# Kernel tuning notes

Measured on AMD Instinct MI355X. Metric: run time of the kernel, lower is better.

Reference implementation:

```python
import math
import jax, jax.numpy as jnp
from jax import lax
import numpy as np

D_MODEL = 1024
BATCH = 8
SEQ = 4096
DEPTH = 2

GRID_W = 64
CTX_LEN = 256
EPS = 1e-6

GLA_HEADS = 4
GLA_DK = D_MODEL // 16
GLA_DV = D_MODEL // 8
GLA_QK = GLA_HEADS * GLA_DK
GLA_V = GLA_HEADS * GLA_DV
GLA_RANK = 16
GLA_TAU = 16.0
GLA_CHUNK = 16

GDN_HEADS = 4
GDN_DK = D_MODEL // 8
GDN_DV = D_MODEL // 8
GDN_QK = GDN_HEADS * GDN_DK
GDN_V = GDN_HEADS * GDN_DV
GDN_CONV_DIM = 2 * GDN_QK + GDN_V
CONV_W = 3
GDN_CHUNK = 64

D_MIX = GLA_V + GDN_V
D_FF = 4 * D_MODEL
PROJ_WIDTHS = (GLA_QK, GLA_QK, GLA_V, GLA_V, GLA_RANK, GDN_CONV_DIM, GDN_V, 2 * GDN_HEADS, 2 * GDN_HEADS)
PROJ_DIM = GLA_QK * 2 + GLA_V * 2 + GLA_RANK + GDN_CONV_DIM + GDN_V + 4 * GDN_HEADS


def rmsnorm(x, g):
    xf = x.astype(jnp.float32)
    y = xf * lax.rsqrt(jnp.mean(xf * xf, axis=-1, keepdims=True) + EPS)
    return (y * g.astype(jnp.float32)).astype(x.dtype)


def l2norm(x):
    return x * lax.rsqrt(jnp.sum(x * x, axis=-1, keepdims=True) + EPS)


def _heads(u, n_heads):
    B, T, _ = u.shape
    return u.reshape(B, T, n_heads, -1).transpose(0, 2, 1, 3)


def short_conv(u, w, rows):
    B, T, C = u.shape
    if rows is not None:
        u = u.reshape(B, rows, GRID_W, C)
    pad = CONV_W // 2
    up = jnp.pad(u, [(0, 0)] * (u.ndim - 2) + [(pad, pad), (0, 0)])
    L = u.shape[-2]
    y = sum(w[i] * up[..., i:i + L, :] for i in range(CONV_W))
    return y.reshape(B, T, C)


def gla_chunked(q, k, v, log_a, S0):
    B, H, T, DK = q.shape
    DV = v.shape[-1]
    C = GLA_CHUNK
    N = T // C
    q = q.reshape(B, H, N, C, DK)
    k = k.reshape(B, H, N, C, DK)
    v = v.reshape(B, H, N, C, DV)
    b = jnp.cumsum(log_a.reshape(B, H, N, C, DK), axis=3)
    b_last = b[:, :, :, -1:, :]
    causal = jnp.tril(jnp.ones((C, C), dtype=bool))[:, :, None]
    diff = b[:, :, :, :, None, :] - b[:, :, :, None, :, :]
    decay = jnp.exp(jnp.where(causal, diff, -jnp.inf))
    scores = jnp.sum(q[:, :, :, :, None, :] * k[:, :, :, None, :, :] * decay, axis=-1)
    intra = jnp.einsum('bhnij,bhnje->bhnie', scores, v)
    dS = jnp.einsum('bhnjd,bhnje->bhnde', k * jnp.exp(b_last - b), v)
    a_chunk = jnp.exp(b_last[:, :, :, 0, :])

    def step(S, inp):
        a_n, dS_n = inp
        return a_n[..., None] * S + dS_n, S

    S_fin, S_prev = lax.scan(step, S0, (jnp.moveaxis(a_chunk, 2, 0), jnp.moveaxis(dS, 2, 0)))
    S_prev = jnp.moveaxis(S_prev, 0, 2)
    inter = jnp.einsum('bhnid,bhnde->bhnie', q * jnp.exp(b), S_prev)
    return (intra + inter).reshape(B, H, T, DV), S_fin


def gdn_chunked(q, k, v, log_alpha, beta, S0):
    B, H, T, DK = q.shape
    DV = v.shape[-1]
    C = GDN_CHUNK
    N = T // C
    q = q.reshape(B, H, N, C, DK)
    k = k.reshape(B, H, N, C, DK)
    v = v.reshape(B, H, N, C, DV)
    beta = beta.reshape(B, H, N, C)
    g = jnp.cumsum(log_alpha.reshape(B, H, N, C), axis=-1)
    g_last = g[..., -1:]
    strict = jnp.tril(jnp.ones((C, C), dtype=bool), -1)
    incl = jnp.tril(jnp.ones((C, C), dtype=bool))
    gdiff = g[..., :, None] - g[..., None, :]
    kk = jnp.einsum('bhnid,bhnjd->bhnij', k, k)
    L = jnp.where(strict, beta[..., :, None] * kk * jnp.exp(jnp.where(strict, gdiff, 0.0)), 0.0)
    A = jnp.eye(C, dtype=L.dtype) + L
    U = lax.linalg.triangular_solve(A, beta[..., None] * v, left_side=True, lower=True, unit_diagonal=True)
    W = lax.linalg.triangular_solve(A, (beta * jnp.exp(g))[..., None] * k, left_side=True, lower=True,
                                    unit_diagonal=True)
    qk = jnp.einsum('bhnid,bhnjd->bhnij', q, k)
    Aqk = jnp.where(incl, qk * jnp.exp(jnp.where(incl, gdiff, 0.0)), 0.0)
    q_dec = q * jnp.exp(g)[..., None]
    k_dec = k * jnp.exp(g_last - g)[..., None]
    a_chunk = jnp.exp(g_last[..., 0])

    def step(S, inp):
        U_n, W_n, Aqk_n, qd_n, kd_n, a_n = inp
        delta = U_n - jnp.einsum('bhcd,bhde->bhce', W_n, S)
        o = jnp.einsum('bhcd,bhde->bhce', qd_n, S) + jnp.einsum('bhij,bhje->bhie', Aqk_n, delta)
        S_new = a_n[..., None, None] * S + jnp.einsum('bhcd,bhce->bhde', kd_n, delta)
        return S_new, o

    xs = tuple(jnp.moveaxis(t, 2, 0) for t in (U, W, Aqk, q_dec, k_dec, a_chunk))
    S_fin, o = lax.scan(step, S0, xs)
    return jnp.moveaxis(o, 0, 2).reshape(B, H, T, DV), S_fin


def prepare_mixers(h, w_in, w_lr, b_lr, conv_w, a_log, dt_bias, rows):
    f32 = jnp.float32
    B, T, _ = h.shape
    p = h @ w_in
    splits = np.cumsum(PROJ_WIDTHS)[:-1].tolist()
    q_a, k_a, v_a, g_a, r_a, qkv_b, g_b, a_b, beta_b = jnp.split(p, splits, axis=-1)
    gla_q = _heads(q_a.astype(f32), GLA_HEADS) * GLA_DK ** -0.5
    gla_k = _heads(k_a.astype(f32), GLA_HEADS)
    gla_v = _heads(v_a.astype(f32), GLA_HEADS)
    lr = jnp.einsum('btr,zrk->zbtk', r_a, w_lr) + b_lr[:, None, None, :]
    gla_log_a = (jax.nn.log_sigmoid(lr.astype(f32)) / GLA_TAU)
    gla_log_a = gla_log_a.reshape(2, B, T, GLA_HEADS, GLA_DK).transpose(0, 1, 3, 2, 4)
    qkv = jax.nn.silu(short_conv(qkv_b, conv_w, rows)).astype(f32)
    q_b, k_b, v_b = jnp.split(qkv, [GDN_QK, 2 * GDN_QK], axis=-1)
    gdn_q = l2norm(_heads(q_b, GDN_HEADS)) * GDN_DK ** -0.5
    gdn_k = l2norm(_heads(k_b, GDN_HEADS))
    gdn_v = _heads(v_b, GDN_HEADS)
    a = a_b.astype(f32).reshape(B, T, 2, GDN_HEADS)
    log_alpha = -jnp.exp(a_log.astype(f32)) * jax.nn.softplus(a + dt_bias.astype(f32))
    gdn_log_alpha = log_alpha.transpose(2, 0, 3, 1)
    gdn_beta = jax.nn.sigmoid(beta_b.astype(f32).reshape(B, T, 2, GDN_HEADS)).transpose(2, 0, 3, 1)
    return dict(gla_q=gla_q, gla_k=gla_k, gla_v=gla_v, gla_log_a=gla_log_a, gla_g=g_a.astype(f32),
                gdn_q=gdn_q, gdn_k=gdn_k, gdn_v=gdn_v, gdn_log_alpha=gdn_log_alpha, gdn_beta=gdn_beta,
                gdn_g=g_b.astype(f32))


def run_mixers(p, init):
    B = p['gla_q'].shape[0]
    if init is None:
        zg = jnp.zeros((B, GLA_HEADS, GLA_DK, GLA_DV), jnp.float32)
        zd = jnp.zeros((B, GDN_HEADS, GDN_DK, GDN_DV), jnp.float32)
        init = (zg, zg, zd, zd)
    o_gla, o_gdn, fin_gla, fin_gdn = 0.0, 0.0, [], []
    for d in range(2):
        f = (lambda u: jnp.flip(u, axis=2)) if d == 1 else (lambda u: u)
        oa, sa = gla_chunked(f(p['gla_q']), f(p['gla_k']), f(p['gla_v']), f(p['gla_log_a'][d]), init[d])
        ob, sb = gdn_chunked(f(p['gdn_q']), f(p['gdn_k']), f(p['gdn_v']), f(p['gdn_log_alpha'][d]),
                             f(p['gdn_beta'][d]), init[2 + d])
        o_gla = o_gla + f(oa)
        o_gdn = o_gdn + f(ob)
        fin_gla.append(sa)
        fin_gdn.append(sb)
    return o_gla, o_gdn, (fin_gla[0], fin_gla[1], fin_gdn[0], fin_gdn[1])


def merge_heads(o_gla, o_gdn, p, gla_norm_g, gdn_norm_g, w_out, dtype):
    B, _, T, _ = o_gla.shape
    ya = rmsnorm(o_gla, gla_norm_g).transpose(0, 2, 1, 3).reshape(B, T, GLA_V) * jax.nn.silu(p['gla_g'])
    yb = rmsnorm(o_gdn, gdn_norm_g).transpose(0, 2, 1, 3).reshape(B, T, GDN_V) * jax.nn.silu(p['gdn_g'])
    return jnp.concatenate([ya, yb], axis=-1).astype(dtype) @ w_out


def sq_relu_mlp(h, w1, w2):
    return jnp.square(jax.nn.relu(h @ w1)) @ w2


def setup_inputs(seed: int = 0) -> dict:
    key = jax.random.key(seed)
    ks = jax.random.split(key, 20)
    f32 = jnp.float32

    def nrm(k, shape, scale):
        return jax.random.normal(k, shape, f32) * scale

    x = nrm(ks[0], (BATCH, SEQ, D_MODEL), 1.0)
    c = nrm(ks[1], (BATCH, D_MODEL), 1.0)
    ctx = nrm(ks[2], (BATCH, CTX_LEN, D_MODEL), 1.0)
    c_ctx = nrm(ks[3], (D_MODEL,), 1.0)
    w_ada = nrm(ks[4], (DEPTH, D_MODEL, 6 * D_MODEL), 0.5 * D_MODEL ** -0.5)
    b_ada = nrm(ks[5], (DEPTH, 6 * D_MODEL), 0.01)
    norm1_g = 1.0 + nrm(ks[6], (DEPTH, D_MODEL), 0.02)
    norm2_g = 1.0 + nrm(ks[7], (DEPTH, D_MODEL), 0.02)
    w_in = nrm(ks[8], (DEPTH, D_MODEL, PROJ_DIM), D_MODEL ** -0.5)
    gla_w_lr = nrm(ks[9], (DEPTH, 2, GLA_RANK, GLA_QK), GLA_RANK ** -0.5)
    gla_b_lr = nrm(ks[10], (DEPTH, 2, GLA_QK), 0.1)
    gdn_conv_w = nrm(ks[11], (DEPTH, CONV_W, GDN_CONV_DIM), CONV_W ** -0.5)
    gdn_a_log = jnp.log(jax.random.uniform(ks[12], (DEPTH, 2, GDN_HEADS), f32, 1.0, 16.0))
    dt = jnp.exp(jax.random.uniform(ks[13], (DEPTH, 2, GDN_HEADS), f32, math.log(1e-3), math.log(1e-1)))
    gdn_dt_bias = dt + jnp.log(-jnp.expm1(-dt))
    gla_norm_g = 1.0 + nrm(ks[14], (DEPTH, GLA_DV), 0.02)
    gdn_norm_g = 1.0 + nrm(ks[15], (DEPTH, GDN_DV), 0.02)
    w_out = nrm(ks[16], (DEPTH, D_MIX, D_MODEL), D_MIX ** -0.5)
    w_ff1 = nrm(ks[17], (DEPTH, D_MODEL, D_FF), D_MODEL ** -0.5)
    w_ff2 = nrm(ks[18], (DEPTH, D_FF, D_MODEL), D_FF ** -0.5)
    final_norm_g = 1.0 + nrm(ks[19], (D_MODEL,), 0.02)
    return {"x": x, "c": c, "ctx": ctx, "c_ctx": c_ctx, "w_ada": w_ada, "b_ada": b_ada,
            "norm1_g": norm1_g, "norm2_g": norm2_g, "w_in": w_in, "gla_w_lr": gla_w_lr,
            "gla_b_lr": gla_b_lr, "gdn_conv_w": gdn_conv_w, "gdn_a_log": gdn_a_log,
            "gdn_dt_bias": gdn_dt_bias, "gla_norm_g": gla_norm_g, "gdn_norm_g": gdn_norm_g,
            "w_out": w_out, "w_ff1": w_ff1, "w_ff2": w_ff2, "final_norm_g": final_norm_g}


def reference(x, c, ctx, c_ctx, w_ada, b_ada, norm1_g, norm2_g, w_in, gla_w_lr, gla_b_lr, gdn_conv_w,
              gdn_a_log, gdn_dt_bias, gla_norm_g, gdn_norm_g, w_out, w_ff1, w_ff2, final_norm_g):
    B, T, _ = x.shape
    rows = T // GRID_W
    xc = ctx
    silu_c = jax.nn.silu(c)
    silu_cc = jax.nn.silu(c_ctx)
    for l in range(DEPTH):
        last = l == DEPTH - 1
        mod_x = (silu_c @ w_ada[l] + b_ada[l])[:, None, :]
        mod_c = silu_cc @ w_ada[l] + b_ada[l]
        sh1x, sc1x, gt1x, sh2x, sc2x, gt2x = jnp.split(mod_x, 6, axis=-1)
        sh1c, sc1c, gt1c, sh2c, sc2c, gt2c = jnp.split(mod_c, 6, axis=-1)
        hx = rmsnorm(x, norm1_g[l]) * (1.0 + sc1x) + sh1x
        hc = rmsnorm(xc, norm1_g[l]) * (1.0 + sc1c) + sh1c
        args = (w_in[l], gla_w_lr[l], gla_b_lr[l], gdn_conv_w[l], gdn_a_log[l], gdn_dt_bias[l])
        p_c = prepare_mixers(hc, *args, None)
# ... rest of the reference not shown
```

## Files before the change

### kernel.hip

```cpp
#ifndef EMU
#include <hip/hip_runtime.h>
#include <hip/hip_cooperative_groups.h>
#include <cstdio>
#include <cstdint>
namespace cg = cooperative_groups;
typedef short bf16x8 __attribute__((ext_vector_type(8)));
typedef short s16x4 __attribute__((ext_vector_type(4)));
typedef float f32x4 __attribute__((ext_vector_type(4)));
typedef float f32x2 __attribute__((ext_vector_type(2)));
typedef unsigned u32x4 __attribute__((ext_vector_type(4)));
typedef unsigned u32x2 __attribute__((ext_vector_type(2)));
#define LAS __attribute__((address_space(3)))
#define DEV __device__ __forceinline__
#define MDEV __device__ __forceinline__
#else
#define LAS
#define DEV static inline __attribute__((always_inline))
#define MDEV inline __attribute__((always_inline))
#endif
typedef unsigned short bf16_t;

#ifndef CFG_BATCH
#define CFG_BATCH 8
#define CFG_SEQ 4096
// ... 101 lines not shown
DEV unsigned pk2(float lo, float hi) { const f32x2 f = {lo, hi}; return __builtin_bit_cast(unsigned, __builtin_convertvector(f, hwbf16x2)); }
#else
DEV unsigned pk2(float lo, float hi) { return f2bf(lo) | (f2bf(hi) << 16); }
#endif
DEV float bf2f(unsigned short s) { return __builtin_bit_cast(float, (unsigned)s << 16); }
DEV float bflo(unsigned u) { return __builtin_bit_cast(float, u << 16); }
DEV float bfhi(unsigned u) { return __builtin_bit_cast(float, u & 0xffff0000u); }
DEV float silu_f(float x) { return x * frcp(1.f + fexp(-x)); }
DEV float sigmoid_f(float x) { return frcp(1.f + fexp(-x)); }
DEV float logsigmoid_f(float x) { return fminf(x, 0.f) - flog(1.f + fexp(-fabsf(x))); }
DEV float softplus_f(float x) { return fmaxf(x, 0.f) + log1pf(fexp(-fabsf(x))); }
DEV float wave_sum(float v) {
#pragma unroll
    for (int o = 1; o < 64; o <<= 1) v += wshfl_xor(v, o);
    return v;
}
DEV int mod_of_row(int row) { return row < RL ? row / SEQ : NB; }
DEV int win_src_col(int n) {
    if (n < 1536) return n;
    if (n < 3584) return n + 16;
    if (n < 3600) return n - 3584 + 1536;
    if (n < 3616) return n;
    return -1;
}

#define PROF_B(t)
#define PROF_E(t)
struct Params {
    const float *x, *c, *ctx, *c_ctx, *w_ada, *b_ada, *norm1_g, *norm2_g, *w_in, *gla_w_lr, *gla_b_lr, *gdn_conv_w, *gdn_a_log, *gdn_dt_bias,
        *gla_norm_g, *gdn_norm_g, *w_out, *w_ff1, *w_ff2, *final_norm_g;
    float* out; unsigned char* ws;
};

template <class VecFn, class ColFn>
DEV void gemv_item(LAS unsigned char* lds, VecFn vecfn, const float* W, int ldw, ColFn colfn, int n0, const float* bias, float* out, int ldo) {
    LAS float* vec = (LAS float*)lds;
    LAS float* red = (LAS float*)(lds + NMOD * D * 4);
    const int tid = tidx(), wave = tid >> 6, lane = tid & 63;
    static_assert((NMOD * D) % NT == 0, "vec staging");
    { float tmp[NMOD * D / NT];
#pragma unroll
      for (int u = 0; u < NMOD * D / NT; ++u) { const int i = tid + u * NT; tmp[u] = vecfn(i / D, i % D); }
#pragma unroll
      for (int u = 0; u < NMOD * D / NT; ++u) vec[tid + u * NT] = tmp[u]; }
    block_sync();
    const int sc = colfn(n0 + lane);
    float acc[NMOD];
#pragma unroll
    for (int b = 0; b < NMOD; ++b) acc[b] = 0.f;
    const int k0 = wave * (D / 8);
    const float* wp = W + (sc >= 0 ? sc : 0);
    const float wm = sc >= 0 ? 1.f : 0.f;
#pragma unroll 1
    for (int k = k0; k < k0 + D / 8; k += 32) {
        float w[32];
#pragma unroll
        for (int u = 0; u < 32; ++u) w[u] = wp[(size_t)(k + u) * ldw];
#pragma unroll
        for (int u = 0; u < 32; ++u) { const float wv = w[u] * wm;
#pragma unroll
            for (int b = 0; b < NMOD; ++b) acc[b] += vec[b * D + k + u] * wv; }
    }
#pragma unroll
    for (int b = 0; b < NMOD; ++b) red[(wave * NMOD + b) * 64 + lane] = acc[b];
    block_sync();
    for (int i = tid; i < NMOD * 64; i += NT) {
        const int b = i >> 6, ln = i & 63; float s = 0.f;
#pragma unroll
        for (int w = 0; w < 8; ++w) s += red[(w * NMOD + b) * 64 + ln];
        const int sc2 = colfn(n0 + ln);
        if (bias && sc2 >= 0) s += bias[sc2];
        out[(size_t)b * ldo + n0 + ln] = s;
    }
    block_sync();
}
template <class ColFn>
DEV void transpose_item(const float* W, int K, int ldw, bf16_t* WT, int nblk, ColFn colfn, LAS float* scr, int item, int lane) {
    const int kb = item / nblk, nb = item % nblk, k0 = 64 * kb, n0 = 64 * nb;
    const int c4 = lane & 15, kr = lane >> 4;
    const int sc = colfn(n0 + 4 * c4);
    { f32x4 tv[16]; const float* wp = W + (sc >= 0 ? sc : 0); const float wm = sc >= 0 ? 1.f : 0.f;
#pragma unroll
      for (int i = 0; i < 16; ++i) tv[i] = *(const f32x4*)(wp + (size_t)(k0 + kr + 4 * i) * ldw);
#pragma unroll
      for (int i = 0; i < 16; ++i) { LAS float* d = scr + (kr + 4 * i) * 65 + 4 * c4; const f32x4 v = tv[i] * wm; d[0] = v[0]; d[1] = v[1]; d[2] = v[2]; d[3] = v[3]; } }
    wave_sync();
    const int c = lane & 7;
#pragma unroll
    for (int j = 0; j < 8; ++j) { const int n = (lane >> 3) + 8 * j; const LAS float* sp = scr + (8 * c) * 65 + n;
        u32x4 o; o.x = pk2(sp[0 * 65], sp[1 * 65]); o.y = pk2(sp[2 * 65], sp[3 * 65]); o.z = pk2(sp[4 * 65], sp[5 * 65]); o.w = pk2(sp[6 * 65], sp[7 * 65]);
        *(u32x4*)(WT + (size_t)(n0 + n) * K + k0 + 8 * c) = o; }
    wave_sync();
}
struct ColId { MDEV int operator()(int n) const { return n; } };
struct ColWin { MDEV int operator()(int n) const { return win_src_col(n); } };

DEV void convert_weights(const Params& P, LAS unsigned char* lds, int vb, int nvb, int layer_set) {
    const int tid = tidx(), wave = tid >> 6, lane = tid & 63;
    LAS float* scr = (LAS float*)(lds + wave * 16896);
    const int gw = vb * NWAVE + wave, NGW = nvb * NWAVE;
    constexpr int I_IN = (D / 64) * (NP / 64), I_OUT = (D / 64) * (D / 64), I_F1 = (D / 64) * (FF / 64), I_F2 = (FF / 64) * (D / 64);
    bf16_t* win0 = (bf16_t*)(P.ws + WS_WIN); bf16_t* win1 = (bf16_t*)(P.ws + WS_WIN + WIN_BYTES);
    bf16_t* wout = (bf16_t*)(P.ws + WS_WOUT); bf16_t* wff1 = (bf16_t*)(P.ws + WS_WFF1); bf16_t* wff2 = (bf16_t*)(P.ws + WS_WFF2);
    const int l = layer_set;
    const int nitems = (l == 0 ? 2 * I_IN : 0) + I_OUT + I_F1 + I_F2;
    for (int it = gw; it < nitems; it += NGW) {
        int r = it;
        if (l == 0) {
            if (r < I_IN) { transpose_item(P.w_in, D, NPROJ, win0, NP / 64, ColWin(), scr, r, lane); continue; } r -= I_IN;
            if (r < I_IN) { transpose_item(P.w_in + (size_t)D * NPROJ, D, NPROJ, win1, NP / 64, ColWin(), scr, r, lane); continue; } r -= I_IN;
        }
        if (r < I_OUT) { transpose_item(P.w_out + (size_t)l * D * D, D, D, wout, D / 64, ColId(), scr, r, lane); continue; } r -= I_OUT;
        if (r < I_F1) { transpose_item(P.w_ff1 + (size_t)l * D * FF, D, FF, wff1, FF / 64, ColId(), scr, r, lane); continue; } r -= I_F1;
        transpose_item(P.w_ff2 + (size_t)l * FF * D, FF, D, wff2, D / 64, ColId(), scr, r, lane);
    }
}

DEV void phase0a(const Params& P, LAS unsigned char* lds, int vb, int nvb) {
    const int tid = tidx();
    { float* ss = (float*)(P.ws + WS_SUMSQ); for (size_t i = (size_t)vb * NT + tid; i < (size_t)5 * ROWS; i += (size_t)nvb * NT) ss[i] = 0.f; }
    float* MOD = (float*)(P.ws + WS_MOD);
    constexpr int NBLK = 6 * D / 64;
    for (int it = vb; it < 2 * NBLK; it += nvb) {
        const int l = it / NBLK, nb = it % NBLK;
        auto vf = [&](int b, int k) { const float v = b < NB ? P.c[(size_t)b * D + k] : P.c_ctx[k]; return silu_f(v); };
        gemv_item(lds, vf, P.w_ada + (size_t)l * D * 6 * D, 6 * D, ColId(), nb * 64, P.b_ada + (size_t)l * 6 * D, MOD + (size_t)l * NMOD * 6 * D, 6 * D);
    }
    block_sync();
    convert_weights(P, lds, vb, nvb, 0);
}

DEV void phase0b(const Params& P, LAS unsigned char* lds, int vb, int nvb) {
    const int tid = tidx(), wave = tid >> 6, lane = tid & 63;
    const float* MOD = (const float*)(P.ws + WS_MOD);
    { float* GS = (float*)(P.ws + WS_GS);
      for (int i = vb * NT + tid; i < 2 * 2 * NMOD * D; i += nvb * NT) {
          const int k = i % D, b = (i / D) % NMOD, wh = (i / (D * NMOD)) & 1, l = i / (D * NMOD * 2);
          const float g = (wh ? P.norm2_g : P.norm1_g)[l * D + k];
          GS[i] = g * (1.f + MOD[((size_t)l * NMOD + b) * 6 * D + (wh ? 4 : 1) * D + k]);
      } }
    constexpr int NB1 = NP / 64, NB2 = FF / 64;
    for (int it = vb; it < 2 * (NB1 + NB2); it += nvb) {
        const int l = it / (NB1 + NB2), r = it % (NB1 + NB2);
        if (r < NB1) {
            auto vf = [&](int b, int k) { return MOD[((size_t)l * NMOD + b) * 6 * D + 0 * D + k]; };
            gemv_item(lds, vf, P.w_in + (size_t)l * D * NPROJ, NPROJ, ColWin(), r * 64, nullptr, (float*)(P.ws + WS_SHW1) + (size_t)l * NMOD * NP, NP);
        } else {
            auto vf = [&](int b, int k) { return MOD[((size_t)l * NMOD + b) * 6 * D + 3 * D + k]; };
            gemv_item(lds, vf, P.w_ff1 + (size_t)l * D * FF, FF, ColId(), (r - NB1) * 64, nullptr, (float*)(P.ws + WS_SHW2) + (size_t)l * NMOD * FF, FF);
        }
    }
    bf16_t* A = (bf16_t*)(P.ws + T_A); float* ss = (float*)(P.ws + WS_SUMSQ);
    for (int row0 = 2 * (vb * NWAVE + wave); row0 < ROWS; row0 += 2 * nvb * NWAVE) {
        f32x4 v[2][4]; const float* scp[2];
#pragma unroll
        for (int u = 0; u < 2; ++u) { const int row = row0 + u; const int b9 = mod_of_row(row);
            const float* xr = row < RL ? P.x + (size_t)row * D : P.ctx + (size_t)(row - RL) * D;
            scp[u] = MOD + (size_t)b9 * 6 * D + 1 * D;
#pragma unroll
            for (int j = 0; j < 4; ++j) v[u][j] = *(const f32x4*)(xr + 4 * (64 * j + lane)); }
#pragma unroll
        for (int u = 0; u < 2; ++u) { const int row = row0 + u; float s = 0.f;
#pragma unroll
            for (int j = 0; j < 4; ++j) {
                const int col = 4 * (64 * j + lane);
                const f32x4 x = v[u][j]; const f32x4 g = *(const f32x4*)(P.norm1_g + col); const f32x4 c = *(const f32x4*)(scp[u] + col);
                s += (x[0] * x[0] + x[1] * x[1]) + (x[2] * x[2] + x[3] * x[3]);
                u32x2 o; o.x = pk2(x[0] * g[0] * (1.f + c[0]), x[1] * g[1] * (1.f + c[1])); o.y = pk2(x[2] * g[2] * (1.f + c[2]), x[3] * g[3] * (1.f + c[3]));
                *(u32x2*)(A + (size_t)row * D + col) = o;
            }
            s = wave_sum(s);
            if (lane == 0) ss[row] = s; }
    }
}

namespace pg8 {
constexpr int BM = 256, BK = 64, HALF = 128, HTB = HALF * BK * 2, STAGE_BYTES = 8 * HTB, NXCD = 8, WGM = 8;
DEV int lds_byte(int r, int c) { const int st = (r >> 4) * 2 + (c >> 5), rr = r & 15, cc = c & 31, ob = rr * 64 + cc * 2; return st * 1024 + (ob ^ (((ob >> 9) & 1) << 5)); }
DEV void stage_rc(int b, int& R, int& C) { const int st = b / 1024, sb = b % 1024, swz = sb ^ (((sb >> 9) & 1) << 5); R = (st >> 1) * 16 + swz / 64; C = (st & 1) * 32 + (swz % 64) / 2; }
DEV int perm32(int rho) { const int n = rho >> 4, i = rho & 15; return 8 * (i >> 2) + 4 * n + (i & 3); }
struct Unit { int pm, pn; };
struct Gemm { const bf16_t* A; const bf16_t* Bt; int M, N, K; };
struct StaticOrder {
    int nM, nN, nwg, G, c;
    MDEV void init(int M, int N, int G_, int c_) { nM = M / BM; nN = N / BM; nwg = nM * nN; G = G_; c = c_; }
    MDEV void tile_of(long L, Unit& u) const {
        int wgid = (int)L; { const int q = nwg / NXCD, r = nwg % NXCD, xcd = wgid % NXCD, off = wgid / NXCD; wgid = (xcd < r ? xcd * (q + 1) : r * (q + 1) + (xcd - r) * q) + off; }
        const int nig = WGM * nN, gid = wgid / nig, fm = gid * WGM, gsz = (nM - fm) < WGM ? (nM - fm) : WGM;
        u.pm = fm + ((wgid % nig) % gsz); u.pn = (wgid % nig) / gsz;
    }
    MDEV bool next(int i, Unit& u) const { const long L = (long)i * G + c; if (L >= nwg) return false; tile_of(L, u); return true; }
};
struct SegOrder {
    StaticOrder so; int pm0, l0, lstride, lcount;
    MDEV void init(int pm0_, int npm, int N, int l0_, int lstride_, int lcount_) { so.init(npm * BM, N, 1, 0); pm0 = pm0_; l0 = l0_; lstride = lstride_; lcount = lcount_; }
    MDEV bool next(int i, Unit& u) const { if (i >= lcount) return false; const long L = (long)l0 + (long)i * lstride; if (L >= so.nwg) return false; so.tile_of(L, u); u.pm += pm0; return true; }
};
#ifndef EMU
DEV unsigned cvt_pk_bf16(float lo, float hi) { return pk2(lo, hi); }
DEV void glds16(const void* g, LAS unsigned char* l) { __builtin_amdgcn_global_load_lds((const unsigned*)g, (LAS unsigned*)l, 16, 0, 0); }
#define PG8_WAIT_V(n) asm volatile("s_waitcnt vmcnt(" #n ")" ::: "memory")
#define PG8_WAIT_L(n) asm volatile("s_waitcnt lgkmcnt(" #n ")" ::: "memory")
#define PG8_BAR __builtin_amdgcn_s_barrier()
#define PG8_SCHED __builtin_amdgcn_sched_barrier(0)
#define PG8_PRIO(x) __builtin_amdgcn_s_setprio(x)
#else
DEV unsigned cvt_pk_bf16(float lo, float hi) { return pk2(lo, hi); }
DEV void glds16(const void* g, unsigned char* l) { memcpy(l + (threadIdx.x & 63) * 16, g, 16); }
#define PG8_WAIT_V(n)
#define PG8_WAIT_L(n)
#define PG8_BAR emu_syncthreads()
#define PG8_SCHED
#define PG8_PRIO(x)
#endif

template <class Epi, class Sched>
DEV void gemm_phase(LAS unsigned char* lds, const Gemm g, const Sched& S, const Epi& E) {
    const int tid = tidx(), wid = uniform_i(tid >> 6), lane = tid & 63, wr = wid >> 2, wc = wid & 3, fr = lane & 15, fq = lane >> 4;
    const int K = g.K, nt = K / BK;
    unsigned voffA[2], voffB[2];
#pragma unroll
    for (int i = 0; i < 2; ++i) { int R, C; stage_rc(tid * 16 + i * 8192, R, C); const int Rb = Epi::PERM ? ((R & ~31) + perm32(R & 31)) : R;
        voffA[i] = (unsigned)(R * K + C) * 2u; voffB[i] = (unsigned)(Rb * K + C) * 2u; }
    const size_t kstep = (size_t)(BK * 2);
    const size_t hstep = (size_t)HALF * K * 2;
// ... 369 lines not shown
                    const float xv = W[m * 64 + 16 * nt + fr];
                    const float bvv = (16 * nt + fr <= m) ? xv : 0.f;
                    acc = mfma4f32(av, bvv, acc);
                }
                wave_sync();
#pragma unroll
                for (int r = 0; r < 4; ++r) W[(16 * bk + 4 * fq + r) * 64 + 16 * nt + fr] = acc[r];
            }
            wave_sync();
        }
        float v[16];
#pragma unroll
        for (int r = 0; r < 16; ++r) { const float a = (bk > 0 && lane < 16 * bk) ? W[(16 * bk + r) * 64 + lane] : 0.f; v[r] = ((16 * bk + r == lane) ? 1.f : 0.f) - a; }
#pragma unroll
        for (int rp = 0; rp < 15; ++rp) {
            const float xp = v[rp];
            const LAS float* lrow = W + (16 * bk + rp) * 64 + 16 * bk;
#pragma unroll
            for (int q4 = (rp + 1) / 4; q4 < 4; ++q4) { const f32x4 lv = *(const LAS f32x4*)(lrow + 4 * q4);
#pragma unroll
                for (int e = 0; e < 4; ++e) if (4 * q4 + e > rp) v[4 * q4 + e] -= lv[e] * xp; }
        }
        wave_sync();
#pragma unroll
        for (int r = 0; r < 16; ++r) if (lane <= 16 * bk + r) W[(16 * bk + r) * 64 + lane] = v[r];
        wave_sync();
    }
    float x[64];
#pragma unroll
    for (int i = 0; i < 64; ++i) x[i] = lane <= i ? W[i * 64 + lane] : 0.f;
    wave_sync();
#pragma unroll
    for (int i = 0; i < 64; ++i) { const int ni = dir ? 63 - i : i; *(LAS bf16_t*)(slot + (ni * 64 + nj) * 2) = (bf16_t)f2bf(x[i]); }
    wave_sync();
#pragma unroll 1
    for (int q = 0; q < 8; ++q) { const int off = (lane + 64 * q) * 16; *(u32x4*)(item + off) = *(const LAS u32x4*)(slot + off); }
    wave_sync();
}
constexpr int PREP_CW = 0, PREP_SLOT0 = 18432, PREP_SLOT_STRIDE = 17408;
constexpr size_t CTL_QUEUE_OFS = 20480;
DEV int queue_pull(const Params& P, int inst, int vb, int first, int total, int lane) {
    unsigned* head = (unsigned*)(P.ws + WS_CTL + CTL_QUEUE_OFS + (size_t)(inst * 8 + (vb & 7)) * 256);
    unsigned k = 0;
#ifndef EMU
    if (lane == 0) k = __hip_atomic_fetch_add(head, 1u, __ATOMIC_RELAXED, __HIP_MEMORY_SCOPE_AGENT);
    k = (unsigned)__builtin_amdgcn_readfirstlane((int)k);
#else
    if (lane == 0) k = __atomic_fetch_add(head, 1u, __ATOMIC_SEQ_CST);
    k = __builtin_bit_cast(unsigned, wshfl(__builtin_bit_cast(float, k), 0));
#endif
    const long u = (long)first + (vb & 7) + 8l * k;
    return u < total ? (int)u : -1;
}
DEV void phase_prep_a(const Params& P, LAS unsigned char* lds, int l, int vb, int nvb) {
    const int tid = tidx(), wave = uniform_i(tid >> 6), lane = tid & 63;
    LAS float* cwl = (LAS float*)(lds + PREP_CW);
    { float tmp[9];
#pragma unroll
      for (int u = 0; u < 9; ++u) tmp[u] = P.gdn_conv_w[(size_t)l * 3 * 1536 + tid + u * NT];
#pragma unroll
      for (int u = 0; u < 9; ++u) cwl[tid + u * NT] = tmp[u]; }
    block_sync();
#pragma unroll 1
    for (int it = vb * NWAVE + wave; it >= 0 && it < NCH * 12; it = queue_pull(P, 2 * l, vb, nvb * NWAVE, NCH * 12, lane)) { const int part = it % 3, gh = it / 3; gdn_conv_unit(P, cwl, l, gh >> 2, gh & 3, part, opaque_i(lane)); }
    block_sync();
    if (l == 1) convert_weights(P, lds, vb, nvb, 1);
}
DEV void phase_prep_b(const Params& P, LAS unsigned char* lds, int l, int vb, int nvb) {
    const int tid = tidx(), wave = uniform_i(tid >> 6), lane = tid & 63;
    LAS unsigned char* slot = lds + wave * PREP_SLOT_STRIDE;
#pragma unroll 1
    for (int it = vb * NWAVE + wave; it >= 0 && it < NCH * 8; it = queue_pull(P, 2 * l + 1, vb, nvb * NWAVE, NCH * 8, lane)) gdn_mat_unit(P, slot, (LAS float*)(slot + 16384), l, it >> 3, (it >> 1) & 3, it & 1, opaque_i(lane));
    block_sync();
}

DEV int swz128(int row, int chunk16) { return row * 128 + (((chunk16) ^ ((row >> 1) & 7)) << 4); }
DEV bf16x8 pack_bf8(const f32x4& a, const f32x4& b) {
    u32x4 w; w.x = pk2(a[0], a[1]); w.y = pk2(a[2], a[3]); w.z = pk2(b[0], b[1]); w.w = pk2(b[2], b[3]); return __builtin_bit_cast(bf16x8, w);
}
DEV bf16x8 join_s4(const s16x4& a, const s16x4& b) { return (bf16x8){a[0], a[1], a[2], a[3], b[0], b[1], b[2], b[3]}; }
DEV bf16x8 afrag_pi256(const LAS unsigned char* tile, int row, int s, int fq) {
    const u32x2 lo = *(const LAS u32x2*)(tile + swz256(row, 4 * s + (fq >> 1)) + (fq & 1) * 8);
    const u32x2 hi = *(const LAS u32x2*)(tile + swz256(row, 4 * s + 2 + (fq >> 1)) + (fq & 1) * 8);
    return __builtin_bit_cast(bf16x8, (u32x4){lo.x, lo.y, hi.x, hi.y});
}
DEV bf16x8 afrag_pi128(const LAS unsigned char* tile, int row, int s, int fq) {
    const u32x2 lo = *(const LAS u32x2*)(tile + swz128(row, 4 * s + (fq >> 1)) + (fq & 1) * 8);
    const u32x2 hi = *(const LAS u32x2*)(tile + swz128(row, 4 * s + 2 + (fq >> 1)) + (fq & 1) * 8);
    return __builtin_bit_cast(bf16x8, (u32x4){lo.x, lo.y, hi.x, hi.y});
}
constexpr int GDN_ITEMS = NB * 16, GLA_ITEMS = NB * 8;
constexpr int GB_K = 0, GB_Q = 16384, GB_T = 32768, GB_AQ = 40960, GB_V = 49152, GB_SC = 57344, GB_SIZE = 58368;

DEV void gdn_chunk_of_step(int b, int dir, int s, int& gc) {
    if (s < NCC) { const int c = dir ? NCC - 1 - s : s; gc = RL / 64 + b * NCC + c; }
    else { const int c2 = s - NCC; const int c = dir ? NCL - 1 - c2 : c2; gc = b * NCL + c; }
}
DEV void gdn_issue_loads(const Params& P, LAS unsigned char* buf, int lw, int lane, int gc, int h, int dir, int dvh);
DEV void gdn_issue_loads(const Params& P, LAS unsigned char* buf, int lw, int lane, int gc, int h, int dir, int dvh) {
    const int row0 = gc * 64;
    const unsigned char* item = P.ws + T_TAQK + (size_t)((gc * 4 + h) * 2 + dir) * TAQK_ITEM;
#pragma unroll
    for (int jj = 0; jj < 4; ++jj) { const int j = 4 * jj + lw, r = 4 * j + (lane >> 4), ch = (lane & 15) ^ (r & 15);
        const bf16_t* rp = gdn_qkvn_row(P.ws, row0 + r) + h * 128 + ch * 8;
        pg8::glds16(rp, buf + GB_Q + 1024 * j); pg8::glds16(rp + 512, buf + GB_K + 1024 * j); }
#pragma unroll
    for (int jj = 0; jj < 2; ++jj) { const int j = 4 * jj + lw, r = 8 * j + (lane >> 3), pos = lane & 7, ch = pos ^ ((r >> 1) & 7);
        pg8::glds16(item + (r * 64 + ch * 8) * 2, buf + GB_T + 1024 * j); pg8::glds16(item + 8192 + (r * 64 + ch * 8) * 2, buf + GB_AQ + 1024 * j);
        pg8::glds16(gdn_qkvn_row(P.ws, row0 + r) + 1024 + h * 128 + dvh * 64 + pos * 8, buf + GB_V + 1024 * j); }
    if (lw == 0) pg8::glds16(item + 16384 + lane * 16, buf + GB_SC);
}
DEV void gdn_scan_item(const Params& P, LAS unsigned char* lds, int item, bool ctx_out) {
    const int tid = tidx(), wave = uniform_i(tid >> 6), lane0 = tid & 63;
    const int b = item % NB, rest = item / NB, h = rest >> 2, dir = (rest >> 1) & 1, dvh = rest & 1;
    constexpr int NS = NCC + NCL;
    const bool loader = wave >= 4; const int lw = wave - 4;
    int gc;
    if (loader) { gdn_chunk_of_step(b, dir, 0, gc); gdn_issue_loads(P, lds, lw, lane0, gc, h, dir, dvh); }
    f32x4 S[8];
#pragma unroll
    for (int i = 0; i < 8; ++i) S[i] = (f32x4){0.f, 0.f, 0.f, 0.f};
    if (loader) VM_DRAIN();
    RAW_BAR();
    for (int s = 0; s < NS; ++s) {
        LAS unsigned char* buf = lds + (s & 1) * GB_SIZE;
        if (loader) {
            if (s + 1 < NS) { gdn_chunk_of_step(b, dir, s + 1, gc); gdn_issue_loads(P, lds + ((s + 1) & 1) * GB_SIZE, lw, opaque_i(lane0), gc, h, dir, dvh); }
        } else {
            gdn_chunk_of_step(b, dir, s, gc);
            const int row0 = gc * 64, n0 = 16 * wave;
            const int lane = opaque_i(lane0), fr = lane & 15, fq = lane >> 4;
            const LAS float* SC = (const LAS float*)(buf + GB_SC);
            bf16x8 Sb[4];
#pragma unroll
            for (int k = 0; k < 4; ++k) Sb[k] = pack_bf8(S[2 * k], S[2 * k + 1]);
            f32x4 rr[4];
            { bf16x8 Af[4][4];
#pragma unroll
              for (int mt = 0; mt < 4; ++mt)
#pragma unroll
                for (int k = 0; k < 4; ++k) Af[mt][k] = afrag_pi256(buf + GB_K, 16 * mt + fr, k, fq);
              f32x4 acc[4];
#pragma unroll
              for (int mt = 0; mt < 4; ++mt) acc[mt] = (f32x4){0.f, 0.f, 0.f, 0.f};
// ... 223 lines not shown
                for (int k = 0; k < 2; ++k) { const int row = 32 * k + 8 * fq + ((lane >> 2) & 3), ch = 4 * cw + 2 * nt + ((lane & 3) >> 1), off = (lane & 1) * 8;
                    Vb[nt][k] = join_s4(lds_tr16(VT + swz256(row, ch) + off), lds_tr16(VT + swz256(row + 4, ch) + off)); }
#pragma unroll
            for (int nt = 0; nt < 2; ++nt)
#pragma unroll
                for (int k = 0; k < 2; ++k) { const f32x4 e0 = *(const LAS f32x4*)(VEC + 32 * k + 4 * fq), e1 = *(const LAS f32x4*)(VEC + 32 * k + 16 + 4 * fq);
                    Sb[nt][k] = pack_bf8(S[2 * k][nt] * e0, S[2 * k + 1][nt] * e1); }
            if (ctx_out || row0 < RL) {
                LAS unsigned char* ost = lds + GL_OST + cw * 4096;
                f32x4 oacc[4][2];
#pragma unroll
                for (int it = 0; it < 4; ++it) {
                    const bf16x8 pf0 = *(const LAS bf16x8*)(lds + GL_P + swz128(16 * it + fr, fq)), pf1 = *(const LAS bf16x8*)(lds + GL_P + swz128(16 * it + fr, 4 + fq));
                    const bf16x8 qp0 = afrag_pi128(QT, 16 * it + fr, 0, fq), qp1 = afrag_pi128(QT, 16 * it + fr, 1, fq);
#pragma unroll
                    for (int nt = 0; nt < 2; ++nt) { f32x4 a = {0.f, 0.f, 0.f, 0.f};
                        a = mfma16(pf0, Vb[nt][0], a); a = mfma16(pf1, Vb[nt][1], a); a = mfma16(qp0, Sb[nt][0], a); a = mfma16(qp1, Sb[nt][1], a);
                        oacc[it][nt] = a; }
                }
#pragma unroll
                for (int it = 0; it < 4; ++it)
#pragma unroll
                    for (int nt = 0; nt < 2; ++nt)
#pragma unroll
                        for (int j = 0; j < 4; ++j) *(LAS bf16_t*)(ost + (16 * it + 4 * fq + j) * 64 + (16 * nt + fr) * 2) = (bf16_t)f2bf(oacc[it][nt][j]);
                wave_sync();
                bf16_t* og = (bf16_t*)(P.ws + T_OGLA) + ((size_t)dir * ROWS + row0) * 512 + h * 128 + 32 * cw;
#pragma unroll
                for (int i = 0; i < 4; ++i) { const int c = lane + 64 * i, row = c >> 2, q4 = c & 3;
                    *(u32x4*)(og + (size_t)row * 512 + q4 * 8) = *(const LAS u32x4*)(ost + row * 64 + q4 * 16); }
            }
#pragma unroll
            for (int dkt = 0; dkt < 4; ++dkt) {
                bf16x8 kt[2];
#pragma unroll
                for (int k = 0; k < 2; ++k) { const int row = 32 * k + 8 * fq + ((lane >> 2) & 3), ch = 2 * dkt + ((lane & 3) >> 1), off = (lane & 1) * 8;
                    kt[k] = join_s4(lds_tr16(KT + swz128(row, ch) + off), lds_tr16(KT + swz128(row + 4, ch) + off)); }
                const f32x4 ac = *(const LAS f32x4*)(VEC + 128 + 16 * dkt + 4 * fq), el = *(const LAS f32x4*)(VEC + 64 + 16 * dkt + 4 * fq);
#pragma unroll
                for (int nt = 0; nt < 2; ++nt) { f32x4 a = {0.f, 0.f, 0.f, 0.f};
                    a = mfma16(kt[0], Vb[nt][0], a); a = mfma16(kt[1], Vb[nt][1], a);
                    S[dkt][nt] = S[dkt][nt] * ac + a * el; }
            }
            LGKM_DRAIN(); PROF_B(21); RAW_BAR(); PROF_E(21);
        }
    }
    VM_DRAIN(); block_sync();
}
DEV void phase_scan(const Params& P, LAS unsigned char* lds, int l, int vb, int nvb) {
    const bool ctx_out = (l == 0);
    for (int it = vb; it < GDN_ITEMS + GLA_ITEMS; it += nvb) {
        if (it < GDN_ITEMS) gdn_scan_item(P, lds, it, ctx_out); else gla_scan_item(P, lds, l, it - GDN_ITEMS, ctx_out);
    }
}

DEV void phase_merge(const Params& P, int l, int vb, int nvb) {
    const int tid = tidx(), wave = tid >> 6, lane = tid & 63;
    const int nrows = l == 1 ? M_LAST : ROWS;
    const bool gdn = lane >= 32; const int c0 = 16 * (lane & 31);
    const bf16_t* O = (const bf16_t*)(P.ws + (gdn ? T_OGDN : T_OGLA));
    float ngv[16];
    { const float* ng = (gdn ? P.gdn_norm_g : P.gla_norm_g) + l * 128 + (c0 & 127);
#pragma unroll
      for (int c = 0; c < 16; ++c) ngv[c] = ng[c]; }
    constexpr int RPI = 2;
    for (int rowb = RPI * (vb * NWAVE + wave); rowb < nrows; rowb += RPI * nvb * NWAVE) {
        u32x4 av[RPI][2], bv[RPI][2], gv[RPI][2];
#pragma unroll
        for (int u = 0; u < RPI; ++u) { const int row = rowb + u < nrows ? rowb + u : nrows - 1;
            const bf16_t* gp = (const bf16_t*)(P.ws + T_PG) + (size_t)row * 1024 + 16 * lane;
#pragma unroll
            for (int e = 0; e < 2; ++e) { av[u][e] = *(const u32x4*)(O + (size_t)row * 512 + c0 + 8 * e); bv[u][e] = *(const u32x4*)(O + ((size_t)ROWS + row) * 512 + c0 + 8 * e); gv[u][e] = *(const u32x4*)(gp + 8 * e); } }
#pragma unroll
        for (int u = 0; u < RPI; ++u) { const int row = rowb + u;
            float o[16]; float ssq = 0.f;
#pragma unroll
            for (int e = 0; e < 2; ++e)
#pragma unroll
                for (int j = 0; j < 4; ++j) { const float x0 = bflo(av[u][e][j]) + bflo(bv[u][e][j]), x1 = bfhi(av[u][e][j]) + bfhi(bv[u][e][j]); o[8 * e + 2 * j] = x0; o[8 * e + 2 * j + 1] = x1; ssq += x0 * x0 + x1 * x1; }
            ssq += wshfl_xor(ssq, 1); ssq += wshfl_xor(ssq, 2); ssq += wshfl_xor(ssq, 4);
            const float rs = frsq(ssq * (1.0f / 128.0f) + EPSN);
            if (row < nrows) {
                bf16_t* yp = ((row < RL || !SKIP_CTX_LAST) ? (bf16_t*)(P.ws + T_Y) + (size_t)row * 1024 : (bf16_t*)(P.ws + WS_YC) + (size_t)(row - RL) * 1024) + 16 * lane;
#pragma unroll
                for (int e = 0; e < 2; ++e) { u32x4 w;
#pragma unroll
                    for (int j = 0; j < 4; ++j) { const int c = 8 * e + 2 * j;
                        w[j] = pk2(o[c] * rs * ngv[c] * silu_f(bflo(gv[u][e][j])), o[c + 1] * rs * ngv[c + 1] * silu_f(bfhi(gv[u][e][j]))); }
                    *(u32x4*)(yp + 8 * e) = w; }
            }
        }
    }
}

DEV void phase_final(const Params& P, int vb, int nvb) {
    const int tid = tidx(), wave = tid >> 6, lane = tid & 63;
    const float* ss = (const float*)(P.ws + WS_SUMSQ) + (size_t)4 * ROWS;
    f32x4 g[4];
#pragma unroll
    for (int j = 0; j < 4; ++j) g[j] = *(const f32x4*)(P.final_norm_g + 4 * (64 * j + lane));
    for (int rowb = 2 * (vb * NWAVE + wave); rowb < RL; rowb += 2 * nvb * NWAVE) {
        f32x4 v[2][4]; float sv[2];
#pragma unroll
        for (int u = 0; u < 2; ++u) { const int row = rowb + u < RL ? rowb + u : RL - 1; sv[u] = ss[row + (lane & 0)];
#pragma unroll
            for (int j = 0; j < 4; ++j) v[u][j] = *(const f32x4*)(P.out + (size_t)row * D + 4 * (64 * j + lane)); }
// ... 190 lines not shown
```

Before: 2.891 ms.

## Software-pipeline weight conversion and norm prep, move layer-1 conversion onto idle scan blocks

The weight transpose/convert loop is now double-buffered, so the next tile's global loads are issued before the current tile is written through LDS. The first-norm prep loop uses contiguous 4-row quads per wave, also double-buffered, and caches the norm-gain times scale vector per modulation row instead of recomputing it for every row. When the grid has more blocks than scan items, the layer-1 weight conversion moves from prep into the scan phase on the blocks that would otherwise idle. The GEMV inner unroll is doubled from 32 to 64 weights, which raises register pressure.

```diff
diff --git a/kernel.hip b/kernel.hip
--- a/kernel.hip
+++ b/kernel.hip
@@ -177,12 +177,12 @@
     const float* wp = W + (sc >= 0 ? sc : 0);
     const float wm = sc >= 0 ? 1.f : 0.f;
 #pragma unroll 1
-    for (int k = k0; k < k0 + D / 8; k += 32) {
-        float w[32];
-#pragma unroll
-        for (int u = 0; u < 32; ++u) w[u] = wp[(size_t)(k + u) * ldw];
-#pragma unroll
-        for (int u = 0; u < 32; ++u) { const float wv = w[u] * wm;
+    for (int k = k0; k < k0 + D / 8; k += 64) {
+        float w[64];
+#pragma unroll
+        for (int u = 0; u < 64; ++u) w[u] = wp[(size_t)(k + u) * ldw];
+#pragma unroll
+        for (int u = 0; u < 64; ++u) { const float wv = w[u] * wm;
 #pragma unroll
             for (int b = 0; b < NMOD; ++b) acc[b] += vec[b * D + k + u] * wv; }
     }
@@ -199,45 +199,68 @@
     }
     block_sync();
 }
-template <class ColFn>
-DEV void transpose_item(const float* W, int K, int ldw, bf16_t* WT, int nblk, ColFn colfn, LAS float* scr, int item, int lane) {
-    const int kb = item / nblk, nb = item % nblk, k0 = 64 * kb, n0 = 64 * nb;
+struct CvItem { const float* W; bf16_t* WT; int K, ldw, nblk, r; bool win; };
+DEV int cv_src_col(const CvItem& c, int n) { return c.win ? win_src_col(n) : n; }
+DEV void cv_load(const CvItem& c, f32x4 (&tv)[16], int lane) {
+    const int kb = c.r / c.nblk, nb = c.r % c.nblk, k0 = 64 * kb, n0 = 64 * nb;
     const int c4 = lane & 15, kr = lane >> 4;
-    const int sc = colfn(n0 + 4 * c4);
-    { f32x4 tv[16]; const float* wp = W + (sc >= 0 ? sc : 0); const float wm = sc >= 0 ? 1.f : 0.f;
-#pragma unroll
-      for (int i = 0; i < 16; ++i) tv[i] = *(const f32x4*)(wp + (size_t)(k0 + kr + 4 * i) * ldw);
-#pragma unroll
-      for (int i = 0; i < 16; ++i) { LAS float* d = scr + (kr + 4 * i) * 65 + 4 * c4; const f32x4 v = tv[i] * wm; d[0] = v[0]; d[1] = v[1]; d[2] = v[2]; d[3] = v[3]; } }
+    const int sc = cv_src_col(c, n0 + 4 * c4);
+    const float* wp = c.W + (sc >= 0 ? sc : 0);
+#pragma unroll
+    for (int i = 0; i < 16; ++i) tv[i] = *(const f32x4*)(wp + (size_t)(k0 + kr + 4 * i) * c.ldw);
+}
+DEV void cv_finish(const CvItem& c, const f32x4 (&tv)[16], LAS float* scr, int lane) {
+    const int kb = c.r / c.nblk, nb = c.r % c.nblk, k0 = 64 * kb, n0 = 64 * nb;
+    const int c4 = lane & 15, kr = lane >> 4;
+    const float wm = cv_src_col(c, n0 + 4 * c4) >= 0 ? 1.f : 0.f;
+#pragma unroll
+    for (int i = 0; i < 16; ++i) { LAS float* d = scr + (kr + 4 * i) * 65 + 4 * c4; const f32x4 v = tv[i] * wm; d[0] = v[0]; d[1] = v[1]; d[2] = v[2]; d[3] = v[3]; }
     wave_sync();
-    const int c = lane & 7;
-#pragma unroll
-    for (int j = 0; j < 8; ++j) { const int n = (lane >> 3) + 8 * j; const LAS float* sp = scr + (8 * c) * 65 + n;
+    const int cc = lane & 7;
+#pragma unroll
+    for (int j = 0; j < 8; ++j) { const int n = (lane >> 3) + 8 * j; const LAS float* sp = scr + (8 * cc) * 65 + n;
         u32x4 o; o.x = pk2(sp[0 * 65], sp[1 * 65]); o.y = pk2(sp[2 * 65], sp[3 * 65]); o.z = pk2(sp[4 * 65], sp[5 * 65]); o.w = pk2(sp[6 * 65], sp[7 * 65]);
-        *(u32x4*)(WT + (size_t)(n0 + n) * K + k0 + 8 * c) = o; }
+        *(u32x4*)(c.WT + (size_t)(n0 + n) * c.K + k0 + 8 * cc) = o; }
     wave_sync();
 }
 struct ColId { MDEV int operator()(int n) const { return n; } };
 struct ColWin { MDEV int operator()(int n) const { return win_src_col(n); } };
 
+DEV CvItem cv_decode(const Params& P, int l, int it) {
+    constexpr int I_IN = (D / 64) * (NP / 64), I_OUT = (D / 64) * (D / 64), I_F1 = (D / 64) * (FF / 64);
+    int r = it; CvItem c;
+    if (l == 0) {
+        if (r < I_IN) { c.W = P.w_in; c.WT = (bf16_t*)(P.ws + WS_WIN); c.K = D; c.ldw = NPROJ; c.nblk = NP / 64; c.r = r; c.win = true; return c; } r -= I_IN;
+        if (r < I_IN) { c.W = P.w_in + (size_t)D * NPROJ; c.WT = (bf16_t*)(P.ws + WS_WIN + WIN_BYTES); c.K = D; c.ldw = NPROJ; c.nblk = NP / 64; c.r = r; c.win = true; return c; } r -= I_IN;
+    }
+    c.win = false;
+    if (r < I_OUT) { c.W = P.w_out + (size_t)l * D * D; c.WT = (bf16_t*)(P.ws + WS_WOUT); c.K = D; c.ldw = D; c.nblk = D / 64; c.r = r; return c; } r -= I_OUT;
+    if (r < I_F1) { c.W = P.w_ff1 + (size_t)l * D * FF; c.WT = (bf16_t*)(P.ws + WS_WFF1); c.K = D; c.ldw = FF; c.nblk = FF / 64; c.r = r; return c; } r -= I_F1;
+    c.W = P.w_ff2 + (size_t)l * FF * D; c.WT = (bf16_t*)(P.ws + WS_WFF2); c.K = FF; c.ldw = D; c.nblk = D / 64; c.r = r; return c;
+}
 DEV void convert_weights(const Params& P, LAS unsigned char* lds, int vb, int nvb, int layer_set) {
     const int tid = tidx(), wave = tid >> 6, lane = tid & 63;
     LAS float* scr = (LAS float*)(lds + wave * 16896);
     const int gw = vb * NWAVE + wave, NGW = nvb * NWAVE;
     constexpr int I_IN = (D / 64) * (NP / 64), I_OUT = (D / 64) * (D / 64), I_F1 = (D / 64) * (FF / 64), I_F2 = (FF / 64) * (D / 64);
-    bf16_t* win0 = (bf16_t*)(P.ws + WS_WIN); bf16_t* win1 = (bf16_t*)(P.ws + WS_WIN + WIN_BYTES);
-    bf16_t* wout = (bf16_t*)(P.ws + WS_WOUT); bf16_t* wff1 = (bf16_t*)(P.ws + WS_WFF1); bf16_t* wff2 = (bf16_t*)(P.ws + WS_WFF2);
     const int l = layer_set;
     const int nitems = (l == 0 ? 2 * I_IN : 0) + I_OUT + I_F1 + I_F2;
-    for (int it = gw; it < nitems; it += NGW) {
-        int r = it;
-        if (l == 0) {
-            if (r < I_IN) { transpose_item(P.w_in, D, NPROJ, win0, NP / 64, ColWin(), scr, r, lane); continue; } r -= I_IN;
-            if (r < I_IN) { transpose_item(P.w_in + (size_t)D * NPROJ, D, NPROJ, win1, NP / 64, ColWin(), scr, r, lane); continue; } r -= I_IN;
-        }
-        if (r < I_OUT) { transpose_item(P.w_out + (size_t)l * D * D, D, D, wout, D / 64, ColId(), scr, r, lane); continue; } r -= I_OUT;
-        if (r < I_F1) { transpose_item(P.w_ff1 + (size_t)l * D * FF, D, FF, wff1, FF / 64, ColId(), scr, r, lane); continue; } r -= I_F1;
-        transpose_item(P.w_ff2 + (size_t)l * FF * D, FF, D, wff2, D / 64, ColId(), scr, r, lane);
+    int it = gw;
+    if (it >= nitems) return;
+    f32x4 ta[16], tb[16];
+    CvItem ca = cv_decode(P, l, it), cb = ca;
+    cv_load(ca, ta, lane);
+#pragma unroll 1
+    for (;;) {
+        int itn = it + NGW; bool hn = itn < nitems;
+        if (hn) { cb = cv_decode(P, l, itn); cv_load(cb, tb, lane); }
+        cv_finish(ca, ta, scr, lane);
+        if (!hn) break;
+        it = itn; itn = it + NGW; hn = itn < nitems;
+        if (hn) { ca = cv_decode(P, l, itn); cv_load(ca, ta, lane); }
+        cv_finish(cb, tb, scr, lane);
+        if (!hn) break;
+        it = itn;
     }
 }
 
@@ -276,26 +299,49 @@
         }
     }
     bf16_t* A = (bf16_t*)(P.ws + T_A); float* ss = (float*)(P.ws + WS_SUMSQ);
-    for (int row0 = 2 * (vb * NWAVE + wave); row0 < ROWS; row0 += 2 * nvb * NWAVE) {
-        f32x4 v[2][4]; const float* scp[2];
-#pragma unroll
-        for (int u = 0; u < 2; ++u) { const int row = row0 + u; const int b9 = mod_of_row(row);
+    constexpr int NQ = ROWS / 4;
+    const int gw = vb * NWAVE + wave, NGW = nvb * NWAVE;
+    const int q_b = (int)(((long)gw * NQ) / NGW), q_e = (int)(((long)(gw + 1) * NQ) / NGW);
+    f32x4 gsr[4]; int gs_b9 = -1;
+#pragma unroll
+    for (int j = 0; j < 4; ++j) gsr[j] = (f32x4){0.f, 0.f, 0.f, 0.f};
+    auto loadq = [&](f32x4 (&v)[4][4], int q) {
+#pragma unroll
+        for (int u = 0; u < 4; ++u) { const int row = 4 * q + u;
             const float* xr = row < RL ? P.x + (size_t)row * D : P.ctx + (size_t)(row - RL) * D;
-            scp[u] = MOD + (size_t)b9 * 6 * D + 1 * D;
 #pragma unroll
             for (int j = 0; j < 4; ++j) v[u][j] = *(const f32x4*)(xr + 4 * (64 * j + lane)); }
-#pragma unroll
-        for (int u = 0; u < 2; ++u) { const int row = row0 + u; float s = 0.f;
+    };
+    auto procq = [&](const f32x4 (&v)[4][4], int q) {
+        const int b9 = mod_of_row(4 * q);
+        if (b9 != gs_b9) { gs_b9 = b9;
+#pragma unroll
+            for (int j = 0; j < 4; ++j) { const int col = 4 * (64 * j + lane);
+                const f32x4 g = *(const f32x4*)(P.norm1_g + col); const f32x4 c = *(const f32x4*)(MOD + (size_t)b9 * 6 * D + 1 * D + col);
+                gsr[j] = g * (1.f + c); } }
+#pragma unroll
+        for (int u = 0; u < 4; ++u) { const int row = 4 * q + u; float s = 0.f;
 #pragma unroll
             for (int j = 0; j < 4; ++j) {
                 const int col = 4 * (64 * j + lane);
-                const f32x4 x = v[u][j]; const f32x4 g = *(const f32x4*)(P.norm1_g + col); const f32x4 c = *(const f32x4*)(scp[u] + col);
+                const f32x4 x = v[u][j]; const f32x4 y = x * gsr[j];
                 s += (x[0] * x[0] + x[1] * x[1]) + (x[2] * x[2] + x[3] * x[3]);
-                u32x2 o; o.x = pk2(x[0] * g[0] * (1.f + c[0]), x[1] * g[1] * (1.f + c[1])); o.y = pk2(x[2] * g[2] * (1.f + c[2]), x[3] * g[3] * (1.f + c[3]));
+                u32x2 o; o.x = pk2(y[0], y[1]); o.y = pk2(y[2], y[3]);
                 *(u32x2*)(A + (size_t)row * D + col) = o;
             }
             s = wave_sum(s);
             if (lane == 0) ss[row] = s; }
+    };
+    f32x4 va[4][4], vb2[4][4];
+    if (q_b < q_e) loadq(va, q_b);
+#pragma unroll 1
+    for (int q = q_b; q < q_e; q += 2) {
+        const bool h1 = q + 1 < q_e;
+        if (h1) loadq(vb2, q + 1);
+        procq(va, q);
+        if (!h1) break;
+        if (q + 2 < q_e) loadq(va, q + 2);
+        procq(vb2, q + 1);
     }
 }
 
@@ -771,6 +817,7 @@
     const long u = (long)first + (vb & 7) + 8l * k;
     return u < total ? (int)u : -1;
 }
+constexpr int GDN_ITEMS = NB * 16, GLA_ITEMS = NB * 8;
 DEV void phase_prep_a(const Params& P, LAS unsigned char* lds, int l, int vb, int nvb) {
     const int tid = tidx(), wave = uniform_i(tid >> 6), lane = tid & 63;
     LAS float* cwl = (LAS float*)(lds + PREP_CW);
@@ -783,7 +830,7 @@
 #pragma unroll 1
     for (int it = vb * NWAVE + wave; it >= 0 && it < NCH * 12; it = queue_pull(P, 2 * l, vb, nvb * NWAVE, NCH * 12, lane)) { const int part = it % 3, gh = it / 3; gdn_conv_unit(P, cwl, l, gh >> 2, gh & 3, part, opaque_i(lane)); }
     block_sync();
-    if (l == 1) convert_weights(P, lds, vb, nvb, 1);
+    if (l == 1 && nvb <= GDN_ITEMS + GLA_ITEMS) convert_weights(P, lds, vb, nvb, 1);
 }
 DEV void phase_prep_b(const Params& P, LAS unsigned char* lds, int l, int vb, int nvb) {
     const int tid = tidx(), wave = uniform_i(tid >> 6), lane = tid & 63;
@@ -808,7 +855,6 @@
     const u32x2 hi = *(const LAS u32x2*)(tile + swz128(row, 4 * s + 2 + (fq >> 1)) + (fq & 1) * 8);
     return __builtin_bit_cast(bf16x8, (u32x4){lo.x, lo.y, hi.x, hi.y});
 }
-constexpr int GDN_ITEMS = NB * 16, GLA_ITEMS = NB * 8;
 constexpr int GB_K = 0, GB_Q = 16384, GB_T = 32768, GB_AQ = 40960, GB_V = 49152, GB_SC = 57344, GB_SIZE = 58368;
 
 DEV void gdn_chunk_of_step(int b, int dir, int s, int& gc) {
@@ -1138,6 +1184,7 @@
     for (int it = vb; it < GDN_ITEMS + GLA_ITEMS; it += nvb) {
         if (it < GDN_ITEMS) gdn_scan_item(P, lds, it, ctx_out); else gla_scan_item(P, lds, l, it - GDN_ITEMS, ctx_out);
     }
+    if (l == 1 && nvb > GDN_ITEMS + GLA_ITEMS && vb >= GDN_ITEMS + GLA_ITEMS) convert_weights(P, lds, vb - (GDN_ITEMS + GLA_ITEMS), nvb - (GDN_ITEMS + GLA_ITEMS), 1);
 }
 
 DEV void phase_merge(const Params& P, int l, int vb, int nvb) {
```

Result: no change. 2.884 ms (-0.2%).
